# Kernel tuning notes

Hardware: AMD Instinct MI355X
Metric: run time of the kernel (lower is better)

Reference implementation:

```python
import jax, jax.numpy as jnp
from jax import lax


D_MODEL = 1024
BATCH = 16
SEQ = 4096
DEPTH = 2
DEC_BATCH = 2
DEC_SEQ = 16384

GRID_W = 64
HEAD_DIM = 64
NA_HEADS = 8
RW_HEADS = 8
NA_WIDTH = NA_HEADS * HEAD_DIM
RW_WIDTH = RW_HEADS * HEAD_DIM
MIX_WIDTH = NA_WIDTH + RW_WIDTH
WIN_ROWS_MAX = 8
WIN_COLS = 16
DECAY_LORA = 64
AAA_LORA = 64
GATE_LORA = 128
N_DIR = 2
RW_COLS = 3 * RW_WIDTH + N_DIR * DECAY_LORA + N_DIR * AAA_LORA + GATE_LORA
PROJ_WIDTH = 3 * NA_WIDTH + RW_COLS
D_FF = 2816
PLE_DIM = 256
NORM_EPS = 1e-6
LNX_EPS = 64e-5
DECAY_SCALE = 0.606531


def rms_norm(x, g):
    xf = x.astype(jnp.float32)
    y = xf * lax.rsqrt(jnp.mean(xf * xf, axis=-1, keepdims=True) + NORM_EPS)
    return (y * g.astype(jnp.float32)).astype(x.dtype)


def swiglu(x, wg, wu, wd):
    return (jax.nn.silu(x @ wg) * (x @ wu)) @ wd


def centred_shift_delta(u):
    prev = jnp.pad(u[:, :-1], ((0, 0), (1, 0), (0, 0)))
    nxt = jnp.pad(u[:, 1:], ((0, 0), (0, 1), (0, 0)))
    return 0.5 * (prev + nxt) - u


def neighbourhood_attention(q, k, v, rpb):
    B, T, _ = q.shape
    rows = T // GRID_W
    wr = min(WIN_ROWS_MAX, rows)
    scale = HEAD_DIM ** -0.5

    def grid(z):
        return z.reshape(B, rows, GRID_W, NA_HEADS, HEAD_DIM)

    qg = grid(q * scale)
    kg = grid(k)
    vg = grid(v)
    col = jnp.arange(GRID_W)
    col_start = jnp.clip(col - WIN_COLS // 2, 0, GRID_W - WIN_COLS)
    col_idx = col_start[:, None] + jnp.arange(WIN_COLS)[None, :]
    col_bias_idx = col_idx - col[:, None] + (WIN_COLS - 1)

    def one_row(args):
        i, q_row = args
        row_start = jnp.clip(i - wr // 2, 0, rows - wr)
        k_rows = lax.dynamic_slice_in_dim(kg, row_start, wr, axis=1)
        v_rows = lax.dynamic_slice_in_dim(vg, row_start, wr, axis=1)
        k_win = k_rows[:, :, col_idx]
        v_win = v_rows[:, :, col_idx]
        row_bias_idx = row_start + jnp.arange(wr) - i + (WIN_ROWS_MAX - 1)
        bias = rpb[:, row_bias_idx[:, None, None], col_bias_idx[None, :, :]]
        s = jnp.einsum('bjhd,bajchd->bhjac', q_row, k_win).astype(jnp.float32)
        s = s + jnp.transpose(bias, (0, 2, 1, 3)).astype(jnp.float32)[None]
        p = jax.nn.softmax(s.reshape(B, NA_HEADS, GRID_W, wr * WIN_COLS), axis=-1)
        p = p.reshape(B, NA_HEADS, GRID_W, wr, WIN_COLS).astype(v.dtype)
        return jnp.einsum('bhjac,bajchd->bjhd', p, v_win)

    o = lax.map(one_row, (jnp.arange(rows), jnp.moveaxis(qg, 1, 0)))
    return jnp.moveaxis(o, 0, 1).reshape(B, T, NA_WIDTH)


def wkv7_scan(r, w, k, v, a, b, reverse):
    T, B, H, N = r.shape

    def step(S, inp):
        r_t, w_t, k_t, v_t, a_t, b_t = inp
        sa = jnp.einsum('bhvk,bhk->bhv', S, a_t)
        S = S * w_t[:, :, None, :] + sa[..., None] * b_t[:, :, None, :] + v_t[..., None] * k_t[:, :, None, :]
        y = jnp.einsum('bhvk,bhk->bhv', S, r_t)
        return S, y

    S0 = jnp.zeros((B, H, N, N), jnp.float32)
    _, y = lax.scan(step, S0, (r, w, k, v, a, b), reverse=reverse)
    return y


def rwkv7_bidirectional(u, mu, w0, w_up, a0, a_up, g_up, k_k, k_a, r_k, lnx_w, lnx_b):
    B, T, _ = u.shape
    out_dtype = u.dtype
    u = (u + mu * centred_shift_delta(u)).astype(jnp.float32)
    r = u[..., 0:RW_WIDTH]
    k = u[..., RW_WIDTH:2 * RW_WIDTH]
    v = u[..., 2 * RW_WIDTH:3 * RW_WIDTH]
    lo = 3 * RW_WIDTH
    w_low = [u[..., lo + d * DECAY_LORA:lo + (d + 1) * DECAY_LORA] for d in range(N_DIR)]
    lo = lo + N_DIR * DECAY_LORA
    a_low = [u[..., lo + d * AAA_LORA:lo + (d + 1) * AAA_LORA] for d in range(N_DIR)]
    lo = lo + N_DIR * AAA_LORA
    g_low = u[..., lo:lo + GATE_LORA]

    def heads(z):
        return z.reshape(B, T, RW_HEADS, HEAD_DIM)

    def tmajor(z):
        return jnp.swapaxes(z, 0, 1)

    g = jax.nn.sigmoid(g_low) @ g_up.astype(jnp.float32)
    kk = heads(k * k_k)
    kk = kk / jnp.maximum(jnp.sqrt(jnp.sum(kk * kk, axis=-1, keepdims=True)), 1e-12)
    rh = heads(r)
    vh = heads(v)
    wkv = None
    bonus = None
    for d in range(N_DIR):
        z = w0[d] + jnp.tanh(w_low[d]) @ w_up[d]
        w = jnp.exp(-DECAY_SCALE * jax.nn.sigmoid(z.astype(jnp.float32)))
        a = jax.nn.sigmoid((a0[d] + a_low[d] @ a_up[d]).astype(jnp.float32))
        kd = heads(k * (1.0 + (a - 1.0) * k_a))
        ah = heads(a)
        y = wkv7_scan(tmajor(rh), tmajor(heads(w)), tmajor(kd), tmajor(vh), tmajor(-kk), tmajor(kk * ah), reverse=(d == 1))
        y = tmajor(y)
        bd = jnp.sum(rh * kd * r_k, axis=-1, keepdims=True) * vh
        wkv = y if wkv is None else wkv + y
        bonus = bd if bonus is None else bonus + bd
    mean = jnp.mean(wkv, axis=-1, keepdims=True)
    var = jnp.mean(jnp.square(wkv - mean), axis=-1, keepdims=True)
    yn = ((wkv - mean) * lax.rsqrt(var + LNX_EPS)).reshape(B, T, RW_WIDTH) * lnx_w + lnx_b
    out = (yn + bonus.reshape(B, T, RW_WIDTH)) * g
    return out.astype(out_dtype)


def encoder_trunk(x, p, w):
    h = x
    for i in range(DEPTH):
        h = h + 0.5 * swiglu(rms_norm(h, w['ffn1_norm'][i]), w['ffn1_wg'][i], w['ffn1_wu'][i], w['ffn1_wd'][i])
        n = rms_norm(h, w['mix_norm'][i])
        proj = n @ w['w_in'][i]
        q = proj[..., 0:NA_WIDTH]
        k = proj[..., NA_WIDTH:2 * NA_WIDTH]
        v = proj[..., 2 * NA_WIDTH:3 * NA_WIDTH]
        y_na = neighbourhood_attention(q, k, v, w['na_rpb'][i])
        y_rw = rwkv7_bidirectional(proj[..., 3 * NA_WIDTH:], w['rw_mu'][i], w['rw_w0'][i], w['rw_w_up'][i],
                                   w['rw_a0'][i], w['rw_a_up'][i], w['rw_g_up'][i], w['rw_k_k'][i],
                                   w['rw_k_a'][i], w['rw_r_k'][i], w['rw_lnx_w'][i], w['rw_lnx_b'][i])
        h = h + jnp.concatenate([y_na, y_rw], axis=-1) @ w['w_out'][i]
        h = h + 0.5 * swiglu(rms_norm(h, w['ffn2_norm'][i]), w['ffn2_wg'][i], w['ffn2_wu'][i], w['ffn2_wd'][i])
        gate = jax.nn.sigmoid(rms_norm(h, w['ple_norm'][i]) @ w['ple_gate'][i])
        h = h + gate * (p[i] @ w['ple_up'][i])
    return rms_norm(h, w['final_norm'])


def setup_inputs(seed: int = 0) -> dict:
    key = jax.random.key(seed)
    ks = jax.random.split(key, 40)
    f32 = jnp.float32

    def nrm(k, shape, scale):
        return jax.random.normal(k, shape, f32) * scale

    L = DEPTH
    return {
        'x_prompt': nrm(ks[0], (BATCH, SEQ, D_MODEL), 1.0),
        'x_sample': nrm(ks[1], (DEC_BATCH, DEC_SEQ, D_MODEL), 1.0),
        'p_prompt': nrm(ks[2], (DEPTH, BATCH, SEQ, PLE_DIM), 1.0),
        'p_sample': nrm(ks[3], (DEPTH, DEC_BATCH, DEC_SEQ, PLE_DIM), 1.0),
        'ffn1_norm': 1.0 + nrm(ks[4], (L, D_MODEL), 0.05),
        'ffn1_wg': nrm(ks[5], (L, D_MODEL, D_FF), D_MODEL ** -0.5),
        'ffn1_wu': nrm(ks[6], (L, D_MODEL, D_FF), D_MODEL ** -0.5),
        'ffn1_wd': nrm(ks[7], (L, D_FF, D_MODEL), D_FF ** -0.5),
        'mix_norm': 1.0 + nrm(ks[8], (L, D_MODEL), 0.05),
        'w_in': nrm(ks[9], (L, D_MODEL, PROJ_WIDTH), D_MODEL ** -0.5),
        'na_rpb': nrm(ks[10], (L, NA_HEADS, 2 * WIN_ROWS_MAX - 1, 2 * WIN_COLS - 1), 0.5),
        'rw_mu': jax.random.uniform(ks[11], (L, RW_COLS), f32),
        'rw_w0': -1.0 + nrm(ks[12], (L, N_DIR, RW_WIDTH), 1.5),
        'rw_w_up': nrm(ks[13], (L, N_DIR, DECAY_LORA, RW_WIDTH), 0.5 * DECAY_LORA ** -0.5),
        'rw_a0': nrm(ks[14], (L, N_DIR, RW_WIDTH), 0.5),
        'rw_a_up': nrm(ks[15], (L, N_DIR, AAA_LORA, RW_WIDTH), 0.5 * AAA_LORA ** -0.5),
        'rw_g_up': nrm(ks[16], (L, GATE_LORA, RW_WIDTH), GATE_LORA ** -0.5),
        'rw_k_k': 0.85 + nrm(ks[17], (L, RW_WIDTH), 0.05),
        'rw_k_a': 1.0 + nrm(ks[18], (L, RW_WIDTH), 0.05),
        'rw_r_k': nrm(ks[19], (L, RW_HEADS, HEAD_DIM), 0.1),
        'rw_lnx_w': 1.0 + nrm(ks[20], (L, RW_WIDTH), 0.05),
        'rw_lnx_b': nrm(ks[21], (L, RW_WIDTH), 0.01),
        'w_out': nrm(ks[22], (L, MIX_WIDTH, D_MODEL), MIX_WIDTH ** -0.5),
        'ffn2_norm': 1.0 + nrm(ks[23], (L, D_MODEL), 0.05),
        'ffn2_wg': nrm(ks[24], (L, D_MODEL, D_FF), D_MODEL ** -0.5),
        'ffn2_wu': nrm(ks[25], (L, D_MODEL, D_FF), D_MODEL ** -0.5),
        'ffn2_wd': nrm(ks[26], (L, D_FF, D_MODEL), D_FF ** -0.5),
        'ple_norm': 1.0 + nrm(ks[27], (L, D_MODEL), 0.05),
        'ple_gate': nrm(ks[28], (L, D_MODEL, D_MODEL), D_MODEL ** -0.5),
        'ple_up': nrm(ks[29], (L, PLE_DIM, D_MODEL), PLE_DIM ** -0.5),
        'final_norm': 1.0 + nrm(ks[30], (D_MODEL,), 0.05),
    }


def reference(x_prompt, x_sample, p_prompt, p_sample, ffn1_norm, ffn1_wg, ffn1_wu, ffn1_wd, mix_norm, w_in,
              na_rpb, rw_mu, rw_w0, rw_w_up, rw_a0, rw_a_up, rw_g_up, rw_k_k, rw_k_a, rw_r_k, rw_lnx_w,
              rw_lnx_b, w_out, ffn2_norm, ffn2_wg, ffn2_wu, ffn2_wd, ple_norm, ple_gate, ple_up, final_norm):
    weights = dict(ffn1_norm=ffn1_norm, ffn1_wg=ffn1_wg, ffn1_wu=ffn1_wu, ffn1_wd=ffn1_wd, mix_norm=mix_norm,
                   w_in=w_in, na_rpb=na_rpb, rw_mu=rw_mu, rw_w0=rw_w0, rw_w_up=rw_w_up, rw_a0=rw_a0,
                   rw_a_up=rw_a_up, rw_g_up=rw_g_up, rw_k_k=rw_k_k, rw_k_a=rw_k_a, rw_r_k=rw_r_k,
                   rw_lnx_w=rw_lnx_w, rw_lnx_b=rw_lnx_b, w_out=w_out, ffn2_norm=ffn2_norm, ffn2_wg=ffn2_wg,
                   ffn2_wu=ffn2_wu, ffn2_wd=ffn2_wd, ple_norm=ple_norm, ple_gate=ple_gate, ple_up=ple_up,
                   final_norm=final_norm)
    y_prompt = encoder_trunk(x_prompt, p_prompt, weights)
    y_sample = encoder_trunk(x_sample, p_sample, weights)
    return (y_prompt, y_sample)
```

## Files before the change

### kernel.hip

```cpp
#include <hip/hip_runtime.h>
#include <hip/hip_cooperative_groups.h>
#include <cstdio>
#include <cstdint>
namespace cg = cooperative_groups;
#ifndef PHM
#define PHM 0xFFFF
#endif
#define PH(k) ((PHM >> (k)) & 1)

#define LAS __attribute__((address_space(3)))
typedef _Float16 h16;
typedef _Float16 h16x2 __attribute__((ext_vector_type(2)));
typedef _Float16 h16x4 __attribute__((ext_vector_type(4)));
typedef _Float16 h16x8 __attribute__((ext_vector_type(8)));
typedef float f32x2 __attribute__((ext_vector_type(2)));
typedef float f32x4 __attribute__((ext_vector_type(4)));
typedef unsigned u32x2 __attribute__((ext_vector_type(2)));
typedef unsigned u32x4 __attribute__((ext_vector_type(4)));
typedef unsigned u32x4a __attribute__((ext_vector_type(4), may_alias));

constexpr int D = 1024, FF = 2816, MP = 65536, MS = 32768, M = MP + MS, TP = 4096, TS = 16384, PLE = 256;
constexpr int NPROJ = 3584;
constexpr int NTHREADS = 512, NWAVES = 8;
constexpr int LDS_BYTES = 147456;
constexpr size_t MiB = 1u << 20;
constexpr size_t WS_CTR = 256;
constexpr size_t WS_W = 1 * MiB;
constexpr size_t WS_SSA = 46 * MiB;
constexpr size_t WS_SSB = 52 * MiB;
constexpr size_t REG_P = 58 * MiB, REG_S = 682 * MiB, WS_END = 994 * MiB;
constexpr size_t OFF_H16 = 0;
constexpr size_t OFF_MIX = 2048;
constexpr size_t OFF_KNA = 4096, OFF_VNA = 5120, OFF_RR = 6144, OFF_RK = 7168, OFF_RV = 8192;
constexpr size_t OFF_LOWS = 9216;
constexpr size_t OFF_ACT = 2048;
constexpr size_t OFF_P16 = 7680;
constexpr size_t OFF_PU = 2048;
constexpr size_t OFF_H16B = 7680;
constexpr size_t OFF_YB = 0, OFF_BSC = 1024;
constexpr size_t OFF_END = 9984;
static_assert(REG_P + OFF_END * MP <= REG_S && REG_S + OFF_END * MS <= WS_END, "group regions");
__device__ __forceinline__ unsigned char* gbuf(unsigned char* ws, int g, size_t off, size_t stride) {
    const size_t reg = g ? REG_S : REG_P, rows = g ? (size_t)MS : (size_t)MP, row0 = g ? (size_t)MP : 0;
    return ws + (reg + off * rows - row0 * stride);
}
#define GB_H16(g)  ((h16*)gbuf(ws, g, OFF_H16, 2048))
#define GB_H16B(g) ((h16*)gbuf(ws, g, OFF_H16B, 2048))
#define GB_MIX(g)  ((h16*)gbuf(ws, g, OFF_MIX, 2048))
#define GB_KNA(g)  ((h16*)gbuf(ws, g, OFF_KNA, 1024))
#define GB_VNA(g)  ((h16*)gbuf(ws, g, OFF_VNA, 1024))
#define GB_RR(g)   ((h16*)gbuf(ws, g, OFF_RR, 1024))
#define GB_RK(g)   ((h16*)gbuf(ws, g, OFF_RK, 1024))
#define GB_RV(g)   ((h16*)gbuf(ws, g, OFF_RV, 1024))
#define GB_LOWS(g) ((h16*)gbuf(ws, g, OFF_LOWS, 768))
#define GB_ACT(g)  ((h16*)gbuf(ws, g, OFF_ACT, 5632))
#define GB_P16(g)  ((h16*)gbuf(ws, g, OFF_P16, 512))
#define GB_PU(g)   ((h16*)gbuf(ws, g, OFF_PU, 2048))
#define GB_YB(g)   ((h16*)gbuf(ws, g, OFF_YB, 1024))
#define GB_BSC(g)  ((float*)gbuf(ws, g, OFF_BSC, 64))
constexpr size_t W_FFN1U = 0;
constexpr size_t W_FFN1D = W_FFN1U + (size_t)5632 * 1024;
constexpr size_t W_IN = W_FFN1D + (size_t)1024 * 2816;
constexpr size_t W_OUT = W_IN + (size_t)3584 * 1024;
constexpr size_t W_FFN2U = W_OUT + (size_t)1024 * 1024;
constexpr size_t W_FFN2D = W_FFN2U + (size_t)5632 * 1024;
constexpr size_t W_GATE = W_FFN2D + (size_t)1024 * 2816;
constexpr size_t W_UP = W_GATE + (size_t)1024 * 1024;
constexpr size_t W_ENDE = W_UP + (size_t)1024 * 256;
static_assert(WS_W + W_ENDE * 2 <= WS_SSA, "weights fit");

enum { I_XP = 0, I_XS, I_PP, I_PS, I_F1N, I_F1G, I_F1U, I_F1D, I_MIXN, I_WIN, I_RPB, I_MU, I_W0, I_WUP, I_A0, I_AUP, I_GUP, I_KK, I_KA, I_RK, I_LNW, I_LNB,
       I_WOUT, I_F2N, I_F2G, I_F2U, I_F2D, I_PLEN, I_PLEG, I_PLEU, I_FINAL, N_IN };
struct Args { const float* in[N_IN]; float* out; unsigned char* ws; };

__device__ __forceinline__ float wave_sum(float v) {
#pragma unroll
    for (int o = 1; o < 64; o <<= 1) v += __shfl_xor(v, o);
    return v;
}
__device__ __forceinline__ unsigned pk2h(float a, float b) { h16x2 p = {(h16)a, (h16)b}; return __builtin_bit_cast(unsigned, p); }
__device__ __forceinline__ h16x2 as_h2(unsigned u) { return __builtin_bit_cast(h16x2, u); }
__device__ __forceinline__ float dot2h(unsigned a, h16x2 b, float c) { return __builtin_amdgcn_fdot2(as_h2(a), b, c, false); }
__device__ __forceinline__ float dot8(u32x4 a, u32x4 b, float c) { const unsigned a0 = a[0], a1 = a[1], a2 = a[2], a3 = a[3], b0 = b[0], b1 = b[1], b2 = b[2], b3 = b[3];
    c = __builtin_amdgcn_fdot2(as_h2(a0), as_h2(b0), c, false); c = __builtin_amdgcn_fdot2(as_h2(a1), as_h2(b1), c, false); c = __builtin_amdgcn_fdot2(as_h2(a2), as_h2(b2), c, false); c = __builtin_amdgcn_fdot2(as_h2(a3), as_h2(b3), c, false); return c; }
__device__ __forceinline__ float dot8w(u32x4 a, h16x2 w0, h16x2 w1, h16x2 w2, h16x2 w3, float c) { const unsigned a0 = a[0], a1 = a[1], a2 = a[2], a3 = a[3];
    c = __builtin_amdgcn_fdot2(as_h2(a0), w0, c, false); c = __builtin_amdgcn_fdot2(as_h2(a1), w1, c, false); c = __builtin_amdgcn_fdot2(as_h2(a2), w2, c, false); c = __builtin_amdgcn_fdot2(as_h2(a3), w3, c, false); return c; }
__device__ __forceinline__ float fma_mix_lo(float p, unsigned v, float o) { asm("v_fma_mix_f32 %0, %1, %2, %0 op_sel_hi:[0,1,0]" : "+v"(o) : "v"(p), "v"(v)); return o; }
__device__ __forceinline__ float fma_mix_hi(float p, unsigned v, float o) { asm("v_fma_mix_f32 %0, %1, %2, %0 op_sel:[0,1,0] op_sel_hi:[0,1,0]" : "+v"(o) : "v"(p), "v"(v)); return o; }
__device__ __forceinline__ float sigmoidf_(float x) { return __builtin_amdgcn_rcpf(1.0f + __expf(-x)); }
__device__ __forceinline__ float row_rstd(const float* ss, int row) {
    const f32x4* p = (const f32x4*)(ss + (size_t)row * 16);
    const f32x4 a = p[0], b = p[1], c = p[2], d = p[3];
    const float s = ((a.x + a.y) + (a.z + a.w)) + ((b.x + b.y) + (b.z + b.w)) + ((c.x + c.y) + (c.z + c.w)) + ((d.x + d.y) + (d.z + d.w));
    return __builtin_amdgcn_rsqf(s * (1.0f / 1024.0f) + 1e-6f);
}
template <int CTRL> __device__ __forceinline__ float dpp_f(float v) { return __builtin_bit_cast(float, __builtin_amdgcn_update_dpp(0, __builtin_bit_cast(int, v), CTRL, 0xF, 0xF, true)); }
__device__ __forceinline__ float row16_sum(float v) {
    v += dpp_f<0xB1>(v);
    v += dpp_f<0x4E>(v);
    v += dpp_f<0x141>(v);
    v += dpp_f<0x140>(v);
    return v;
}
__device__ __forceinline__ void grid_sync(cg::grid_group& grid) {
    asm volatile("s_waitcnt vmcnt(0) lgkmcnt(0)" ::: "memory"); grid.sync();
    __builtin_amdgcn_fence(__ATOMIC_ACQUIRE, "agent"); asm volatile("s_waitcnt vmcnt(0)" ::: "memory"); }

namespace pg8 {
constexpr int BM = 256, BK = 64, HALF = 128, HTB = HALF * BK * 2, STAGE_BYTES = 8 * HTB, NXCD = 8, WGM = 8;
__host__ __device__ __forceinline__ int lds_byte(int r, int c) { const int st = (r >> 4) * 2 + (c >> 5), rr = r & 15, cc = c & 31, ob = rr * 64 + cc * 2; return st * 1024 + (ob ^ (((ob >> 9) & 1) << 5)); }
__host__ __device__ __forceinline__ void stage_rc(int b, int& R, int& C) { const int st = b / 1024, sb = b % 1024, swz = sb ^ (((sb >> 9) & 1) << 5); R = (st >> 1) * 16 + swz / 64; C = (st & 1) * 32 + (swz % 64) / 2; }
__host__ __device__ __forceinline__ int perm32(int rho) { const int n = rho >> 4, i = rho & 15; return 8 * (i >> 2) + 4 * n + (i & 3); }
struct Unit { int pm, pn; };
struct Gemm { const h16* A; const h16* Bt; int M, N, K, lda; };
struct StaticOrder {
    int nM, nN, nwg, G, c, pm0;
    __device__ void init(int M_, int N_, int G_, int c_, int pm0_) { nM = M_ / BM; nN = N_ / BM; nwg = nM * nN; G = G_; c = c_; pm0 = pm0_; }
    __device__ bool next(int i, Unit& u) const {
        const long L = (long)i * G + c; if (L >= nwg) return false;
        int wgid = (int)L; { const int q = nwg / NXCD, r = nwg % NXCD, xcd = wgid % NXCD, off = wgid / NXCD; wgid = (xcd < r ? xcd * (q + 1) : r * (q + 1) + (xcd - r) * q) + off; }
        const int nig = WGM * nN, gid = wgid / nig, fm = gid * WGM, gsz = (nM - fm) < WGM ? (nM - fm) : WGM;
        u.pm = pm0 + fm + ((wgid % nig) % gsz); u.pn = (wgid % nig) / gsz; return true;
    }
};
typedef f32x4 Acc[2][2][4][2];

template <class Epi>
__device__ __forceinline__ void gemm_phase(LAS unsigned char* lds, const Gemm g, const StaticOrder& S, const Epi& E, const int tid) {
    const int wid = __builtin_amdgcn_readfirstlane(tid >> 6), lane = tid & 63, wr = wid >> 2, wc = wid & 3, fr = lane & 15, fq = lane >> 4;
    const int K = g.K, nt = K / BK, lda = g.lda;
    unsigned voffA[2], voffB[2];
#pragma unroll
    for (int i = 0; i < 2; ++i) { int R, C; stage_rc(tid * 16 + i * 8192, R, C); const int Rb = Epi::PERM ? ((R & ~31) + perm32(R & 31)) : R;
        voffA[i] = (unsigned)(R * lda + C) * 2u; voffB[i] = (unsigned)(Rb * K + C) * 2u; }
    const size_t kstep = (size_t)(BK * 2);
    const size_t hstepA = (size_t)HALF * lda * 2, hstepB = (size_t)HALF * K * 2;
    const size_t tstepA = 2 * hstepA, tstepB = 2 * hstepB;
    const unsigned ldsw = (unsigned)wid * 1024u;
    const int aoff = lds_byte(wr * 64 + fr, fq * 8), boff = lds_byte(wc * 32 + fr, fq * 8);
#define PG8_SA(b, h) (((b) * 2 + (h)) * HTB)
#define PG8_SB(b, h) ((4 + (b) * 2 + (h)) * HTB)
#define PG8_STAGE(bufoff, gbase, voff) do { _Pragma("unroll") for (int _i = 0; _i < 2; ++_i) \
        __builtin_amdgcn_global_load_lds((const unsigned*)((const char*)(gbase) + (voff)[_i]), (LAS unsigned*)(lds + (bufoff) + ldsw + _i * 8192), 16, 0, 0); } while (0)
#define PG8_LDA(dst, b, h) do { _Pragma("unroll") for (int m = 0; m < 4; ++m) _Pragma("unroll") for (int k = 0; k < 2; ++k) dst[m][k] = *(const LAS h16x8*)(lds + PG8_SA(b, h) + aoff + m * 2048 + k * 1024); } while (0)
#define PG8_LDB(dst, b, h) do { _Pragma("unroll") for (int n = 0; n < 2; ++n) _Pragma("unroll") for (int k = 0; k < 2; ++k) dst[n][k] = *(const LAS h16x8*)(lds + PG8_SB(b, h) + boff + n * 2048 + k * 1024); } while (0)
#define PG8_MMA(ai, bj, At, Bt) do { __builtin_amdgcn_s_setprio(1); _Pragma("unroll") for (int m = 0; m < 4; ++m) _Pragma("unroll") for (int n = 0; n < 2; ++n) _Pragma("unroll") for (int k = 0; k < 2; ++k) \
        acc[ai][bj][m][n] = __builtin_amdgcn_mfma_f32_16x16x32_f16(Bt[n][k], At[m][k], acc[ai][bj][m][n], 0, 0, 0); __builtin_amdgcn_s_setprio(0); } while (0)
#define PG8_WAIT_V(n) asm volatile("s_waitcnt vmcnt(" #n ")" ::: "memory")
#define PG8_WAIT_L(n) asm volatile("s_waitcnt lgkmcnt(" #n ")" ::: "memory")
#define PG8_BAR __builtin_amdgcn_s_barrier()
#define PG8_SCHED __builtin_amdgcn_sched_barrier(0)
    Unit cur, nxt; int ui = 0;
    if (!S.next(0, cur)) return;
    f32x4 acc[2][2][4][2];
#pragma unroll
    for (int a = 0; a < 2; ++a)
#pragma unroll
        for (int b = 0; b < 2; ++b)
#pragma unroll
            for (int m = 0; m < 4; ++m)
#pragma unroll
                for (int n = 0; n < 2; ++n) acc[a][b][m][n] = (f32x4){0.f, 0.f, 0.f, 0.f};
    h16x8 At[4][2], B0[2][2], B1[2][2];
    const char* cA = (const char*)g.A + (size_t)cur.pm * tstepA; const char* cB = (const char*)g.Bt + (size_t)cur.pn * tstepB;
    PG8_STAGE(PG8_SB(0, 0), cB, voffB); PG8_STAGE(PG8_SB(0, 1), cB + hstepB, voffB); PG8_STAGE(PG8_SA(0, 0), cA, voffA); PG8_STAGE(PG8_SA(0, 1), cA + hstepA, voffA);
    if (wr == 1) PG8_BAR;
    PG8_WAIT_V(2); PG8_BAR;
// ... 149 lines not shown
                asm volatile("" ::: "memory");
            }
    }
};
}

__device__ __forceinline__ void convert_matrix(const float* W, int K, int N, const float* gamma, h16* WT, int mode, LAS float* scr, int gw, int NGW, int lane) {
    const int nblk = N / 32, nitems = (K / 64) * nblk;
    for (int item = gw; item < nitems; item += NGW) {
        const int kb = item / nblk, nb = item % nblk, k0 = 64 * kb, n0 = 32 * nb;
        const int drow0 = (mode == 0) ? n0 : ((n0 >> 7) * 256 + (n0 & 127) + (mode == 2 ? 128 : 0));
#pragma unroll 8
        for (int i = 0; i < 32; ++i) { const int kk = 2 * i + (lane >> 5); float v = W[(size_t)(k0 + kk) * N + n0 + (lane & 31)]; if (gamma) v *= gamma[k0 + kk]; scr[kk * 33 + (lane & 31)] = v; }
        asm volatile("s_waitcnt lgkmcnt(0)" ::: "memory");
        const int c = lane & 7;
#pragma unroll
        for (int j = 0; j < 4; ++j) { const int n = (lane >> 3) + 8 * j; const LAS float* s = scr + (8 * c) * 33 + n;
            u32x4 o; o.x = pk2h(s[0 * 33], s[1 * 33]); o.y = pk2h(s[2 * 33], s[3 * 33]); o.z = pk2h(s[4 * 33], s[5 * 33]); o.w = pk2h(s[6 * 33], s[7 * 33]);
            *(u32x4*)(WT + (size_t)(drow0 + n) * K + k0 + 8 * c) = o; }
        asm volatile("s_waitcnt lgkmcnt(0)" ::: "memory");
    }
}

__device__ __forceinline__ void phase_convert(const Args& a, int layer, LAS unsigned char* lds, int tid, int lane, int wave, int bid, int G) {
    LAS float* scr = (LAS float*)(lds + wave * 16384);
    const int gw = bid * NWAVES + wave, NGW = G * NWAVES;
    h16* W = (h16*)(a.ws + WS_W);
    const size_t l = (size_t)layer;
    convert_matrix(a.in[I_F1G] + l * D * FF, D, FF, a.in[I_F1N] + l * D, W + W_FFN1U, 1, scr, gw, NGW, lane);
    convert_matrix(a.in[I_F1U] + l * D * FF, D, FF, a.in[I_F1N] + l * D, W + W_FFN1U, 2, scr, gw, NGW, lane);
    convert_matrix(a.in[I_F1D] + l * FF * D, FF, D, nullptr, W + W_FFN1D, 0, scr, gw, NGW, lane);
    convert_matrix(a.in[I_WIN] + l * D * 3456, D, 3456, a.in[I_MIXN] + l * D, W + W_IN, 0, scr, gw, NGW, lane);
    convert_matrix(a.in[I_WOUT] + l * D * D, D, D, nullptr, W + W_OUT, 0, scr, gw, NGW, lane);
    convert_matrix(a.in[I_F2G] + l * D * FF, D, FF, a.in[I_F2N] + l * D, W + W_FFN2U, 1, scr, gw, NGW, lane);
    convert_matrix(a.in[I_F2U] + l * D * FF, D, FF, a.in[I_F2N] + l * D, W + W_FFN2U, 2, scr, gw, NGW, lane);
    convert_matrix(a.in[I_F2D] + l * FF * D, FF, D, nullptr, W + W_FFN2D, 0, scr, gw, NGW, lane);
    convert_matrix(a.in[I_PLEG] + l * D * D, D, D, a.in[I_PLEN] + l * D, W + W_GATE, 0, scr, gw, NGW, lane);
    convert_matrix(a.in[I_PLEU] + l * PLE * D, PLE, D, nullptr, W + W_UP, 0, scr, gw, NGW, lane);
    { u32x4* z = (u32x4*)(W + W_IN + (size_t)3456 * 1024); const int n16 = 128 * 1024 * 2 / 16;
      for (int i = bid * NTHREADS + tid; i < n16; i += G * NTHREADS) z[i] = (u32x4){0u, 0u, 0u, 0u}; }
    if (layer == 0) {
        unsigned char* ws = a.ws; h16* Hp = GB_H16B(0); h16* Hs = GB_H16B(1); float* ss = (float*)(a.ws + WS_SSB);
        for (int m = gw; m < M; m += NGW) {
            h16* H = (m < MP) ? Hp : Hs;
            const float* xr = (m < MP) ? a.in[I_XP] + (size_t)m * D : a.in[I_XS] + (size_t)(m - MP) * D;
            const f32x4* x4 = (const f32x4*)xr + lane; float s = 0.f;
            u32x2* o = (u32x2*)(H + (size_t)m * D) + lane;
#pragma unroll
            for (int j = 0; j < 4; ++j) { const f32x4 v = x4[64 * j]; s += (v.x * v.x + v.y * v.y) + (v.z * v.z + v.w * v.w); u32x2 w; w.x = pk2h(v.x, v.y); w.y = pk2h(v.z, v.w); o[64 * j] = w; }
            s = wave_sum(s);
            if (lane < 16) ss[(size_t)m * 16 + lane] = (lane == 0) ? s : 0.f;
        }
    }
}

__device__ __forceinline__ void convert_p(const Args& a, int layer, int g, int nb, int cb, int tid) {
    unsigned char* ws = a.ws; const int rows = g ? MS : MP, row0 = g ? MP : 0;
    u32x2* o = (u32x2*)(GB_P16(g) + (size_t)row0 * PLE);
    const f32x4* p = (const f32x4*)((g ? a.in[I_PS] + (size_t)layer * MS * PLE : a.in[I_PP] + (size_t)layer * MP * PLE));
    const int N4 = rows * PLE / 4;
    for (int i = cb * NTHREADS + tid; i < N4; i += nb * NTHREADS) { const f32x4 v = p[i]; u32x2 w; w.x = pk2h(v.x, v.y); w.y = pk2h(v.z, v.w); o[i] = w; }
}

constexpr int NA_PITCH = 144;
constexpr int NA_VOFF = 512 * NA_PITCH;
constexpr int NA_PP = 67;
__device__ __forceinline__ void na_item(const Args& a, int layer, int item, LAS unsigned char* lds, int tid, int lane, int wave) {
    int tok0, i, rows;
    if (item < 1024) { tok0 = (item >> 6) * TP; i = item & 63; rows = 64; } else { const int it2 = item - 1024; tok0 = MP + (it2 >> 8) * TS; i = it2 & 255; rows = 256; }
    int rs = i - 4; rs = rs < 0 ? 0 : (rs > rows - 8 ? rows - 8 : rs);
    unsigned char* ws = a.ws; const int g = item < 1024 ? 0 : 1;
    h16* MIX = GB_MIX(g); const h16* KNA = GB_KNA(g); const h16* VNA = GB_VNA(g);
    const float* rpb = a.in[I_RPB] + (size_t)layer * 8 * 15 * 31;
    const int wtok0 = tok0 + rs * 64;
    const int j = lane, aw = wave;
    const int tokq = tok0 + i * 64 + j;
    int cs = j - 8; cs = cs < 0 ? 0 : (cs > 48 ? 48 : cs);
#pragma unroll 1
    for (int h = 0; h < 8; ++h) {
#pragma unroll
        for (int it = 0; it < 8; ++it) { const int key = (tid >> 3) + 64 * it, ch = tid & 7;
            const u32x4 kv = *(const u32x4*)(KNA + (size_t)(wtok0 + key) * 512 + h * 64 + ch * 8);
            const u32x4 vv = *(const u32x4*)(VNA + (size_t)(wtok0 + key) * 512 + h * 64 + ch * 8);
            *(LAS u32x4*)(lds + key * NA_PITCH + ch * 16) = kv; *(LAS u32x4*)(lds + NA_VOFF + key * NA_PITCH + ch * 16) = vv; }
        u32x4 qv[8];
#pragma unroll
        for (int c = 0; c < 8; ++c) qv[c] = *(const u32x4*)(MIX + (size_t)tokq * 1024 + h * 64 + c * 8);
        __syncthreads();
        float sc[16];
        const float* bias = rpb + ((size_t)h * 15 + (rs + aw - i + 7)) * 31 + (cs - j + 15);
#pragma unroll
        for (int c = 0; c < 16; ++c) {
            const LAS unsigned char* kp = lds + (aw * 64 + cs + c) * NA_PITCH; float s = 0.f;
#pragma unroll
            for (int c8 = 0; c8 < 8; ++c8) { const u32x4 kk = *(const LAS u32x4*)(kp + c8 * 16); s = dot8(qv[c8], kk, s); }
            sc[c] = s + bias[c];
            asm volatile("" ::: "memory");
        }
        float mx = sc[0];
#pragma unroll
        for (int c = 1; c < 16; ++c) mx = fmaxf(mx, sc[c]);
        float l = 0.f;
#pragma unroll
        for (int c = 0; c < 16; ++c) { sc[c] = __expf(sc[c] - mx); l += sc[c]; }
        float o[64];
#pragma unroll
        for (int d = 0; d < 64; ++d) o[d] = 0.f;
#pragma unroll
        for (int c = 0; c < 16; ++c) {
            const LAS unsigned char* vp = lds + NA_VOFF + (aw * 64 + cs + c) * NA_PITCH; const float p = sc[c];
#pragma unroll
            for (int c8 = 0; c8 < 8; ++c8) { const u32x4 vv = *(const LAS u32x4*)(vp + c8 * 16);
#pragma unroll
                for (int e = 0; e < 4; ++e) { const unsigned ve = vv[e]; o[c8 * 8 + 2 * e] = fma_mix_lo(p, ve, o[c8 * 8 + 2 * e]); o[c8 * 8 + 2 * e + 1] = fma_mix_hi(p, ve, o[c8 * 8 + 2 * e + 1]); } }
            asm volatile("" ::: "memory");
        }
        __syncthreads();
        LAS float* part = (LAS float*)lds + (size_t)(aw * 64 + j) * NA_PP;
#pragma unroll
        for (int d = 0; d < 64; ++d) part[d] = o[d];
        part[64] = mx; part[65] = l;
        __syncthreads();
        {
            const int jq = tid & 63, e8 = tid >> 6;
            float mw[8], M_ = -3.0e38f;
#pragma unroll
            for (int w = 0; w < 8; ++w) { mw[w] = ((const LAS float*)lds)[(size_t)(w * 64 + jq) * NA_PP + 64]; M_ = fmaxf(M_, mw[w]); }
            float L = 0.f, ov[8];
#pragma unroll
            for (int e = 0; e < 8; ++e) ov[e] = 0.f;
#pragma unroll
            for (int w = 0; w < 8; ++w) { const float f = __expf(mw[w] - M_); const LAS float* pw = (const LAS float*)lds + (size_t)(w * 64 + jq) * NA_PP; L += f * pw[65];
#pragma unroll
                for (int e = 0; e < 8; ++e) ov[e] += f * pw[e8 * 8 + e]; }
            const float inv = 1.0f / L;
            u32x4 w4; w4.x = pk2h(ov[0] * inv, ov[1] * inv); w4.y = pk2h(ov[2] * inv, ov[3] * inv); w4.z = pk2h(ov[4] * inv, ov[5] * inv); w4.w = pk2h(ov[6] * inv, ov[7] * inv);
            *(u32x4*)(MIX + (size_t)(tok0 + i * 64 + jq) * 1024 + h * 64 + e8 * 8) = w4;
        }
        __syncthreads();
    }
}

__device__ __forceinline__ float shiftmix(const h16* base, size_t stride, int t, int T, float mu) {
    const float c = (float)base[0];
    const float p = (t > 0) ? (float)*(base - stride) : 0.f;
    const float n = (t < T - 1) ? (float)*(base + stride) : 0.f;
    return c + mu * (0.5f * (p + n) - c);
}
constexpr int SC_CH = 32;
constexpr int SC_OPB = SC_CH * 6 * 64 * 4;
constexpr int SC_YOFF = 2 * SC_OPB;
constexpr int SC_YB = SC_CH * 64 * 4;
constexpr int SC_XOFF = SC_YOFF + 2 * SC_YB;
__device__ __forceinline__ float wave_sum_fast(float v) {
    v = row16_sum(v);
    { const auto r = __builtin_amdgcn_permlane16_swap(__builtin_bit_cast(unsigned, v), __builtin_bit_cast(unsigned, v), false, false);
      const unsigned r0 = r[0], r1 = r[1]; v = __builtin_bit_cast(float, r0) + __builtin_bit_cast(float, r1); }
    { const auto r = __builtin_amdgcn_permlane32_swap(__builtin_bit_cast(unsigned, v), __builtin_bit_cast(unsigned, v), false, false);
      const unsigned r0 = r[0], r1 = r[1]; v = __builtin_bit_cast(float, r0) + __builtin_bit_cast(float, r1); }
    return v;
}
__device__ __forceinline__ float mix3(h16 p, h16 c, h16 n, float mu) { const float cf = (float)c; return cf + mu * (0.5f * ((float)p + (float)n) - cf); }
struct ScanWin { h16 r[10], k[10], v[10], wl[10], al[10]; };
template <int R>
__device__ __forceinline__ void scan_flush(LAS unsigned char* lds, int cf, int pw, int lane, int d, int T, int tok0, int h, int rowbase, h16* Yf, h16* Yb) {
    const LAS float* yb = (const LAS float*)(lds + SC_YOFF + (cf & 1) * SC_YB);
    const int s = pw * 8 + (lane >> 3); const int g = cf * SC_CH + s; const int t = d ? (T - 1 - g) : g;
    if (R == 4) {
        const int r8 = (lane & 7) * 8;
        const f32x4 y0 = *(const LAS f32x4*)(yb + s * 64 + r8), y1 = *(const LAS f32x4*)(yb + s * 64 + r8 + 4);
        u32x4 w4; w4.x = pk2h(y0.x, y0.y); w4.y = pk2h(y0.z, y0.w); w4.z = pk2h(y1.x, y1.y); w4.w = pk2h(y1.z, y1.w);
        if (d == 0) *(u32x4*)(Yf + (size_t)(tok0 + t) * 1024 + 512 + h * 64 + r8) = w4; else *(u32x4*)(Yb + (size_t)(tok0 + t) * 512 + h * 64 + r8) = w4;
    } else {
        const int r4 = (lane & 7) * 4;
        const f32x4 y0 = *(const LAS f32x4*)(yb + s * 32 + r4);
        u32x2 w2; w2.x = pk2h(y0.x, y0.y); w2.y = pk2h(y0.z, y0.w);
        if (d == 0) *(u32x2*)(Yf + (size_t)(tok0 + t) * 1024 + 512 + h * 64 + rowbase + r4) = w2; else *(u32x2*)(Yb + (size_t)(tok0 + t) * 512 + h * 64 + rowbase + r4) = w2;
    }
}
template <int R>
__device__ __forceinline__ void scan_item(const Args& a, int layer, int q, int rowhalf, LAS unsigned char* lds, int tid, int lane, int wave) {
    int tok0, T, h, d;
    if (q < 32) { tok0 = MP + (q >> 4) * TS; T = TS; h = (q >> 1) & 7; d = q & 1; } else { const int q2 = q - 32; tok0 = (q2 >> 4) * TP; T = TP; h = (q2 >> 1) & 7; d = q2 & 1; }
    const int nch = T / SC_CH, rowbase = rowhalf * 16 * R;
    unsigned char* ws = a.ws; const int g = q < 32 ? 1 : 0;
    const h16* RR = GB_RR(g); const h16* RK = GB_RK(g); const h16* RV = GB_RV(g); const h16* LOWS = GB_LOWS(g);
    h16* Yf = GB_MIX(g); h16* Yb = GB_YB(g); float* BSC = GB_BSC(g);
    const size_t l = (size_t)layer;
    if (wave >= 4) {
        const int pw = wave - 4, j = lane, col = h * 64 + j;
        const float* mu = a.in[I_MU] + l * 1920;
        const float mu_r = mu[col], mu_k = mu[512 + col], mu_v = mu[1024 + col], mu_wl = mu[1536 + d * 64 + j], mu_al = mu[1536 + 128 + d * 64 + j];
        const float k_k = a.in[I_KK][l * 512 + col], k_a = a.in[I_KA][l * 512 + col], r_k = a.in[I_RK][l * 512 + col];
        const float w0 = a.in[I_W0][(l * 2 + d) * 512 + col], a0 = a.in[I_A0][(l * 2 + d) * 512 + col];
        h16x2 wup[32], aup[32];
        { const float* wu = a.in[I_WUP] + ((l * 2 + d) * 64) * 512 + col; const float* au = a.in[I_AUP] + ((l * 2 + d) * 64) * 512 + col;
#pragma unroll
          for (int i2 = 0; i2 < 32; ++i2) { const float w0_ = wu[0], w1_ = wu[512], a0_ = au[0], a1_ = au[512]; wu += 1024; au += 1024; asm volatile("" : "+v"(wu), "+v"(au));
              wup[i2] = (h16x2){(h16)w0_, (h16)w1_}; aup[i2] = (h16x2){(h16)a0_, (h16)a1_}; } }
        LAS unsigned char* xsb = lds + SC_XOFF + pw * 2048;
        ScanWin cur, nxt;
#define SCAN_LOAD_WIN(W_, cp_) do { const int g0_ = (cp_) * SC_CH + pw * 8; \
            _Pragma("unroll") for (int w = 0; w < 10; ++w) { const int tt = d ? (T - 1 - g0_) + 1 - w : g0_ - 1 + w; const bool ok = (tt >= 0) && (tt < T); const size_t tok = (size_t)(tok0 + (ok ? tt : 0)); \
                const h16 z_ = (h16)0.f; const h16 r_ = RR[tok * 512 + col], k_ = RK[tok * 512 + col], v_ = RV[tok * 512 + col], wl_ = LOWS[tok * 384 + d * 64 + j], al_ = LOWS[tok * 384 + 128 + d * 64 + j]; \
                W_.r[w] = ok ? r_ : z_; W_.k[w] = ok ? k_ : z_; W_.v[w] = ok ? v_ : z_; W_.wl[w] = ok ? wl_ : z_; W_.al[w] = ok ? al_ : z_; } } while (0)
        SCAN_LOAD_WIN(cur, 0);
        for (int c = -1; c < nch; ++c) {
            if (c >= 1) scan_flush<R>(lds, c - 1, pw, lane, d, T, tok0, h, rowbase, Yf, Yb);
            if (c + 1 < nch) {
                const int cp = c + 1; LAS float* op = (LAS float*)(lds + (cp & 1) * SC_OPB);
                if (c + 2 < nch) SCAN_LOAD_WIN(nxt, c + 2);
#pragma unroll
                for (int s8 = 0; s8 < 8; ++s8) {
                    const int s = pw * 8 + s8; const int g = cp * SC_CH + s; const int t = d ? (T - 1 - g) : g; const size_t tok = (size_t)(tok0 + t);
                    const float wl = mix3(cur.wl[s8], cur.wl[s8 + 1], cur.wl[s8 + 2], mu_wl);
                    const float al = mix3(cur.al[s8], cur.al[s8 + 1], cur.al[s8 + 2], mu_al);
                    const float rr = mix3(cur.r[s8], cur.r[s8 + 1], cur.r[s8 + 2], mu_r);
                    const float kk0 = mix3(cur.k[s8], cur.k[s8 + 1], cur.k[s8 + 2], mu_k);
                    const float vv = mix3(cur.v[s8], cur.v[s8 + 1], cur.v[s8 + 2], mu_v);
                    const float e2 = __expf(2.0f * wl); const float th = 1.0f - 2.0f * __builtin_amdgcn_rcpf(e2 + 1.0f);
                    LAS h16* xs = (LAS h16*)(xsb + s8 * 256);
                    xs[j] = (h16)th; xs[64 + j] = (h16)al;
                    float z = w0, az = a0;
#pragma unroll
                    for (int c8 = 0; c8 < 8; ++c8) { const u32x4 xw = *(const LAS u32x4a*)((const LAS unsigned char*)xs + c8 * 16), xa = *(const LAS u32x4a*)((const LAS unsigned char*)xs + 128 + c8 * 16);
                        z = dot8w(xw, wup[c8 * 4 + 0], wup[c8 * 4 + 1], wup[c8 * 4 + 2], wup[c8 * 4 + 3], z);
                        az = dot8w(xa, aup[c8 * 4 + 0], aup[c8 * 4 + 1], aup[c8 * 4 + 2], aup[c8 * 4 + 3], az); }
                    const float wdec = __expf(-0.606531f * sigmoidf_(z)); const float av = sigmoidf_(az);
                    float kk = kk0 * k_k; const float n2 = wave_sum_fast(kk * kk); kk = kk * __builtin_amdgcn_rcpf(fmaxf(__builtin_amdgcn_sqrtf(n2), 1e-12f));
                    const float kd = kk0 * (1.0f + (av - 1.0f) * k_a); const float bb = kk * av;
                    const float bs = wave_sum_fast(rr * kd * r_k);
                    if (lane == 0 && rowhalf == 0) BSC[(tok * 8 + h) * 2 + d] = bs;
                    LAS float* o = op + s * 384 + j;
                    o[0] = -kk; o[64] = wdec; o[128] = bb; o[192] = kd; o[256] = rr; o[320] = vv;
                }
                cur = nxt;
            }
            __syncthreads();
        }
        scan_flush<R>(lds, nch - 1, pw, lane, d, T, tok0, h, rowbase, Yf, Yb);
#undef SCAN_LOAD_WIN
    } else {
        constexpr int RL = R / 2;
        const int ri = lane >> 3, ci = lane & 7;
        const int yrow = wave * 8 * RL + ri * RL, vrow = rowbase + yrow;
        f32x2 S[RL][4];
#pragma unroll
        for (int i = 0; i < RL; ++i)
#pragma unroll
            for (int c2 = 0; c2 < 4; ++c2) S[i][c2] = (f32x2){0.f, 0.f};
        typedef float vecR __attribute__((ext_vector_type(RL)));
        __syncthreads();
        for (int c = 0; c < nch; ++c) {
            const LAS f32x4* op = (const LAS f32x4*)(lds + (c & 1) * SC_OPB);
            LAS float* yb = (LAS float*)(lds + SC_YOFF + (c & 1) * SC_YB);
            f32x4 a0 = op[2 * ci], a1 = op[2 * ci + 1], w0 = op[16 + 2 * ci], w1 = op[17 + 2 * ci], b0 = op[32 + 2 * ci], b1 = op[33 + 2 * ci];
            f32x4 k0 = op[48 + 2 * ci], k1 = op[49 + 2 * ci], r0 = op[64 + 2 * ci], r1 = op[65 + 2 * ci]; vecR v4 = *(const LAS vecR*)((const LAS float*)op + 320 + vrow);
#pragma unroll 2
            for (int s = 0; s < SC_CH; ++s) {
                const int sn = (s + 1 < SC_CH) ? s + 1 : s; const LAS f32x4* on = op + sn * 96;
                const f32x4 na0 = on[2 * ci], na1 = on[2 * ci + 1], nw0 = on[16 + 2 * ci], nw1 = on[17 + 2 * ci], nb0 = on[32 + 2 * ci], nb1 = on[33 + 2 * ci];
                const f32x4 nk0 = on[48 + 2 * ci], nk1 = on[49 + 2 * ci], nr0 = on[64 + 2 * ci], nr1 = on[65 + 2 * ci]; const vecR nv4 = *(const LAS vecR*)((const LAS float*)on + 320 + vrow);
                const f32x2 av[4] = {{a0.x, a0.y}, {a0.z, a0.w}, {a1.x, a1.y}, {a1.z, a1.w}}, wv[4] = {{w0.x, w0.y}, {w0.z, w0.w}, {w1.x, w1.y}, {w1.z, w1.w}};
                const f32x2 bv[4] = {{b0.x, b0.y}, {b0.z, b0.w}, {b1.x, b1.y}, {b1.z, b1.w}}, kv[4] = {{k0.x, k0.y}, {k0.z, k0.w}, {k1.x, k1.y}, {k1.z, k1.w}};
                const f32x2 rv[4] = {{r0.x, r0.y}, {r0.z, r0.w}, {r1.x, r1.y}, {r1.z, r1.w}};
                float sa[RL];
#pragma unroll
                for (int i = 0; i < RL; ++i) { f32x2 p = S[i][0] * av[0]; p = S[i][1] * av[1] + p; p = S[i][2] * av[2] + p; p = S[i][3] * av[3] + p;
                    float t = p.x + p.y; t += dpp_f<0xB1>(t); t += dpp_f<0x4E>(t); t += dpp_f<0x141>(t); sa[i] = t; }
                vecR y;
#pragma unroll
                for (int i = 0; i < RL; ++i) { const f32x2 sa2 = {sa[i], sa[i]}, v2 = {v4[i], v4[i]};
#pragma unroll
                    for (int c2 = 0; c2 < 4; ++c2) S[i][c2] = S[i][c2] * wv[c2] + sa2 * bv[c2] + v2 * kv[c2];
                    f32x2 p = S[i][0] * rv[0]; p = S[i][1] * rv[1] + p; p = S[i][2] * rv[2] + p; p = S[i][3] * rv[3] + p;
                    float t = p.x + p.y; t += dpp_f<0xB1>(t); t += dpp_f<0x4E>(t); t += dpp_f<0x141>(t); y[i] = t; }
                if (ci == 0) *(LAS vecR*)(yb + s * (32 * RL) + yrow) = y;
                a0 = na0; a1 = na1; w0 = nw0; w1 = nw1; b0 = nb0; b1 = nb1; k0 = nk0; k1 = nk1; r0 = nr0; r1 = nr1; v4 = nv4;
            }
            __syncthreads();
        }
    }
}

__device__ __forceinline__ void rwpost_tile(const Args& a, int layer, int tile, LAS unsigned char* lds, int tid, int lane, int wave, const h16x2 (&gup)[64]) {
    const size_t l = (size_t)layer; const int col = tid, h = wave;
    const int m0 = tile * 64; int tok0s, T; if (m0 < MP) { T = TP; tok0s = (m0 / TP) * TP; } else { T = TS; tok0s = MP + ((m0 - MP) / TS) * TS; }
    unsigned char* ws = a.ws; const int g = m0 < MP ? 0 : 1;
    const h16* LOWS = GB_LOWS(g); const h16* RV = GB_RV(g); h16* MIX = GB_MIX(g); const h16* Yb = GB_YB(g); const float* BSC = GB_BSC(g);
    const float* mu = a.in[I_MU] + l * 1920;
    LAS h16* G = (LAS h16*)lds;
    { const int c = tid & 127; const float mug = mu[1536 + 256 + c];
#pragma unroll 4
      for (int e = tid; e < 64 * 128; e += NTHREADS) { const int tk = e >> 7; const int m = m0 + tk; const int t = m - tok0s;
        const float gl = shiftmix(LOWS + (size_t)m * 384 + 256 + c, 384, t, T, mug); G[e] = (h16)sigmoidf_(gl); } }
    const float mu_v = mu[1024 + col], lw = a.in[I_LNW][l * 512 + col], lb = a.in[I_LNB][l * 512 + col];
    __syncthreads();
#pragma unroll 1
    for (int tk0 = 0; tk0 < 64; tk0 += 8) {
        h16 ym[8], yb[8], rv[10]; float b0[8], b1[8];
#pragma unroll
        for (int w = 0; w < 10; ++w) { const int m = m0 + tk0 - 1 + w; const int t = m - tok0s; const bool ok = (t >= 0) && (t < T); const h16 v = RV[(size_t)(ok ? m : m0) * 512 + col]; rv[w] = ok ? v : (h16)0.f; }
#pragma unroll
        for (int jj = 0; jj < 8; ++jj) { const size_t m = (size_t)(m0 + tk0 + jj); ym[jj] = MIX[m * 1024 + 512 + col]; yb[jj] = Yb[m * 512 + col]; b0[jj] = BSC[(m * 8 + h) * 2]; b1[jj] = BSC[(m * 8 + h) * 2 + 1]; }
#pragma unroll
        for (int jj = 0; jj < 8; ++jj) {
            const int tk = tk0 + jj; const size_t m = (size_t)(m0 + tk);
            float gg = 0.f;
#pragma unroll
            for (int c8 = 0; c8 < 16; ++c8) { const u32x4 x = *(const LAS u32x4a*)((const LAS unsigned char*)G + tk * 256 + c8 * 16);
                gg = dot8w(x, gup[c8 * 4 + 0], gup[c8 * 4 + 1], gup[c8 * 4 + 2], gup[c8 * 4 + 3], gg); }
            const float wkv = (float)ym[jj] + (float)yb[jj];
            const float mean = wave_sum_fast(wkv) * (1.0f / 64.0f); const float dv = wkv - mean; const float var = wave_sum_fast(dv * dv) * (1.0f / 64.0f);
            const float yn = dv * __builtin_amdgcn_rsqf(var + 64e-5f) * lw + lb;
            const float vv = mix3(rv[jj], rv[jj + 1], rv[jj + 2], mu_v);
            MIX[m * 1024 + 512 + col] = (h16)((yn + (b0[jj] + b1[jj]) * vv) * gg);
        }
    }
    __syncthreads();
}

#define STAGE_ARGS const Args& args, int layer, int g, int nb, int cb, LAS unsigned char* lds
#define FRESH_TID int tid = threadIdx.x; asm volatile("" : "+v"(tid)); const int lane = tid & 63, wave = __builtin_amdgcn_readfirstlane(tid >> 6); (void)lane; (void)wave;
__device__ __forceinline__ int g_rows(int g) { return g ? MS : MP; }
__device__ __forceinline__ int g_pm0(int g) { return g ? MP / 256 : 0; }
template <class Epi> __device__ __forceinline__ void run_gemm(LAS unsigned char* lds, const h16* A, int lda, const h16* Bt, int N, int K, int g, int nb, int cb, const Epi& E, int tid) {
    pg8::Gemm gm{A, Bt, g_rows(g), N, K, lda}; pg8::StaticOrder S; S.init(g_rows(g), N, nb, cb, g_pm0(g)); pg8::gemm_phase(lds, gm, S, E, tid);
}
__device__ __forceinline__ void st_ffn_up(STAGE_ARGS, int which) {
    FRESH_TID unsigned char* ws = args.ws; const h16* W = (const h16*)(ws + WS_W);
    pg8::EpiSwiglu E{GB_ACT(g), (const float*)(ws + (which ? WS_SSA : WS_SSB))};
    run_gemm(lds, which ? GB_H16(g) : GB_H16B(g), D, W + (which ? W_FFN2U : W_FFN1U), 2 * FF, D, g, nb, cb, E, tid);
}
__device__ __forceinline__ void st_ffn_down(STAGE_ARGS, int which) {
    FRESH_TID unsigned char* ws = args.ws; const h16* W = (const h16*)(ws + WS_W); float* out = args.out;
    const bool first = (which == 0 && layer == 0);
    const float* rp = first ? args.in[I_XP] : (const float*)out; const float* rsm = first ? args.in[I_XS] - (size_t)MP * D : (const float*)out;
    pg8::EpiResid E{rp, rsm, out, GB_H16(g), (float*)(ws + WS_SSA), 0.5f};
    run_gemm(lds, GB_ACT(g), FF, W + (which ? W_FFN2D : W_FFN1D), D, FF, g, nb, cb, E, tid);
}
__device__ __forceinline__ void st_win(STAGE_ARGS) {
    FRESH_TID unsigned char* ws = args.ws; const h16* W = (const h16*)(ws + WS_W);
    pg8::EpiProj E{GB_MIX(g), GB_KNA(g), (size_t)512 * g_rows(g), GB_LOWS(g), (const float*)(ws + WS_SSA)};
    run_gemm(lds, GB_H16(g), D, W + W_IN, NPROJ, D, g, nb, cb, E, tid);
}
__device__ __forceinline__ void st_wout(STAGE_ARGS) {
    FRESH_TID unsigned char* ws = args.ws; const h16* W = (const h16*)(ws + WS_W); float* out = args.out;
    pg8::EpiResid E{out, out, out, GB_H16(g), (float*)(ws + WS_SSA), 1.0f};
    run_gemm(lds, GB_MIX(g), D, W + W_OUT, D, D, g, nb, cb, E, tid);
}
__device__ __forceinline__ void st_pu(STAGE_ARGS) {
    FRESH_TID unsigned char* ws = args.ws; const h16* W = (const h16*)(ws + WS_W);
    int kpu = PLE; asm volatile("" : "+s"(kpu));
    pg8::EpiPU E{GB_PU(g)};
    run_gemm(lds, GB_P16(g), kpu, W + W_UP, D, kpu, g, nb, cb, E, tid);
}
__device__ __forceinline__ void st_ple(STAGE_ARGS) {
    FRESH_TID unsigned char* ws = args.ws; const h16* W = (const h16*)(ws + WS_W); float* out = args.out;
    pg8::EpiPle E{out, GB_H16B(g), (float*)(ws + WS_SSB), (const float*)(ws + WS_SSA), GB_PU(g)};
    run_gemm(lds, GB_H16(g), D, W + W_GATE, D, D, g, nb, cb, E, tid);
}
__device__ __forceinline__ void st_rwpost(STAGE_ARGS) {
    FRESH_TID const int t0 = g ? MP / 64 : 0, nt = g_rows(g) / 64;
    h16x2 gup[64];
    { const float* gu = args.in[I_GUP] + (size_t)layer * 128 * 512 + tid;
#pragma unroll
      for (int i2 = 0; i2 < 64; ++i2) { const float g0 = gu[0], g1 = gu[512]; gu += 1024; asm volatile("" : "+v"(gu)); gup[i2] = (h16x2){(h16)g0, (h16)g1}; } }
    for (int tile = cb; tile < nt; tile += nb) rwpost_tile(args, layer, t0 + tile, lds, tid, lane, wave, gup);
}
__device__ __forceinline__ void st_convp(STAGE_ARGS) { FRESH_TID convert_p(args, layer, g, nb, cb, tid); }

__device__ __forceinline__ void sub_sync(unsigned* ctr, unsigned target) {
    asm volatile("s_waitcnt vmcnt(0) lgkmcnt(0)" ::: "memory");
    __syncthreads();
    if (threadIdx.x == 0) {
        __builtin_amdgcn_fence(__ATOMIC_RELEASE, "agent"); asm volatile("s_waitcnt vmcnt(0)" ::: "memory");
        __hip_atomic_fetch_add(ctr, 1u, __ATOMIC_RELAXED, __HIP_MEMORY_SCOPE_AGENT);
        while (__hip_atomic_load(ctr, __ATOMIC_RELAXED, __HIP_MEMORY_SCOPE_AGENT) < target) __builtin_amdgcn_s_sleep(2);
    }
    __syncthreads();
// ... 86 lines not shown
```

Baseline: 18.92 ms.

## Compute scan decay/a LoRA up-projections with MFMA instead of per-lane dot8

The per-token decay and a-gate LoRA up-projections (64x64 per head) in the scan producer waves were computed with per-lane dot8 loops over LDS-broadcast inputs. They now batch the 8 tokens of each wave and run 16x16x32 f16 MFMAs against B fragments held in registers. Results are staged through a new LDS region and read back per lane. This cuts VALU work in the scan prologue but adds LDS round trips and a restructured three-phase loop, and rows 8-15 of the MFMA tile are padding, so half of each MFMA's output is wasted.

```diff
diff --git a/kernel.hip b/kernel.hip
--- a/kernel.hip
+++ b/kernel.hip
@@ -13,6 +13,7 @@
 typedef _Float16 h16x2 __attribute__((ext_vector_type(2)));
 typedef _Float16 h16x4 __attribute__((ext_vector_type(4)));
 typedef _Float16 h16x8 __attribute__((ext_vector_type(8)));
+typedef _Float16 h16x8a __attribute__((ext_vector_type(8), may_alias));
 typedef float f32x2 __attribute__((ext_vector_type(2)));
 typedef float f32x4 __attribute__((ext_vector_type(4)));
 typedef unsigned u32x2 __attribute__((ext_vector_type(2)));
@@ -468,6 +469,8 @@
 constexpr int SC_YOFF = 2 * SC_OPB;
 constexpr int SC_YB = SC_CH * 64 * 4;
 constexpr int SC_XOFF = SC_YOFF + 2 * SC_YB;
+constexpr int SC_ZOFF = SC_XOFF + 8192;
+static_assert(SC_ZOFF + 4 * 4096 <= LDS_BYTES, "scan LDS");
 __device__ __forceinline__ float wave_sum_fast(float v) {
     v = row16_sum(v);
     { const auto r = __builtin_amdgcn_permlane16_swap(__builtin_bit_cast(unsigned, v), __builtin_bit_cast(unsigned, v), false, false);
@@ -509,11 +512,19 @@
         const float mu_r = mu[col], mu_k = mu[512 + col], mu_v = mu[1024 + col], mu_wl = mu[1536 + d * 64 + j], mu_al = mu[1536 + 128 + d * 64 + j];
         const float k_k = a.in[I_KK][l * 512 + col], k_a = a.in[I_KA][l * 512 + col], r_k = a.in[I_RK][l * 512 + col];
         const float w0 = a.in[I_W0][(l * 2 + d) * 512 + col], a0 = a.in[I_A0][(l * 2 + d) * 512 + col];
-        h16x2 wup[32], aup[32];
-        { const float* wu = a.in[I_WUP] + ((l * 2 + d) * 64) * 512 + col; const float* au = a.in[I_AUP] + ((l * 2 + d) * 64) * 512 + col;
-#pragma unroll
-          for (int i2 = 0; i2 < 32; ++i2) { const float w0_ = wu[0], w1_ = wu[512], a0_ = au[0], a1_ = au[512]; wu += 1024; au += 1024; asm volatile("" : "+v"(wu), "+v"(au));
-              wup[i2] = (h16x2){(h16)w0_, (h16)w1_}; aup[i2] = (h16x2){(h16)a0_, (h16)a1_}; } }
+        h16x8 bw[4][2], ba[4][2];
+        { const int n = lane & 15, kg = lane >> 4;
+          const float* wu = a.in[I_WUP] + ((l * 2 + d) * 64 + 8 * kg) * 512 + h * 64 + n; const float* au = a.in[I_AUP] + ((l * 2 + d) * 64 + 8 * kg) * 512 + h * 64 + n;
+#pragma unroll
+          for (int ks = 0; ks < 2; ++ks) {
+#pragma unroll
+              for (int e = 0; e < 8; ++e) {
+                  const float w_0 = wu[0], w_1 = wu[16], w_2 = wu[32], w_3 = wu[48], a_0 = au[0], a_1 = au[16], a_2 = au[32], a_3 = au[48];
+                  wu += 512; au += 512; asm volatile("" : "+v"(wu), "+v"(au));
+                  bw[0][ks][e] = (h16)w_0; bw[1][ks][e] = (h16)w_1; bw[2][ks][e] = (h16)w_2; bw[3][ks][e] = (h16)w_3;
+                  ba[0][ks][e] = (h16)a_0; ba[1][ks][e] = (h16)a_1; ba[2][ks][e] = (h16)a_2; ba[3][ks][e] = (h16)a_3; }
+              wu += 24 * 512; au += 24 * 512; asm volatile("" : "+v"(wu), "+v"(au)); } }
+        LAS float* zl = (LAS float*)(lds + SC_ZOFF + pw * 4096);
         LAS unsigned char* xsb = lds + SC_XOFF + pw * 2048;
         ScanWin cur, nxt;
 #define SCAN_LOAD_WIN(W_, cp_) do { const int g0_ = (cp_) * SC_CH + pw * 8; \
@@ -528,20 +539,37 @@
                 if (c + 2 < nch) SCAN_LOAD_WIN(nxt, c + 2);
 #pragma unroll
                 for (int s8 = 0; s8 < 8; ++s8) {
-                    const int s = pw * 8 + s8; const int g = cp * SC_CH + s; const int t = d ? (T - 1 - g) : g; const size_t tok = (size_t)(tok0 + t);
                     const float wl = mix3(cur.wl[s8], cur.wl[s8 + 1], cur.wl[s8 + 2], mu_wl);
                     const float al = mix3(cur.al[s8], cur.al[s8 + 1], cur.al[s8 + 2], mu_al);
+                    const float e2 = __expf(2.0f * wl); const float th = 1.0f - 2.0f * __builtin_amdgcn_rcpf(e2 + 1.0f);
+                    LAS h16* xs = (LAS h16*)(xsb + s8 * 256);
+                    xs[j] = (h16)th; xs[64 + j] = (h16)al;
+                }
+                {
+                    const LAS unsigned char* xr = xsb + (lane & 7) * 256 + (lane >> 4) * 16;
+                    const h16x8 xw0 = *(const LAS h16x8a*)(xr), xw1 = *(const LAS h16x8a*)(xr + 64), xa0 = *(const LAS h16x8a*)(xr + 128), xa1 = *(const LAS h16x8a*)(xr + 192);
+                    f32x4 accw[4], acca[4];
+#pragma unroll
+                    for (int nt = 0; nt < 4; ++nt) {
+                        accw[nt] = __builtin_amdgcn_mfma_f32_16x16x32_f16(xw0, bw[nt][0], (f32x4){0.f, 0.f, 0.f, 0.f}, 0, 0, 0);
+                        accw[nt] = __builtin_amdgcn_mfma_f32_16x16x32_f16(xw1, bw[nt][1], accw[nt], 0, 0, 0);
+                        acca[nt] = __builtin_amdgcn_mfma_f32_16x16x32_f16(xa0, ba[nt][0], (f32x4){0.f, 0.f, 0.f, 0.f}, 0, 0, 0);
+                        acca[nt] = __builtin_amdgcn_mfma_f32_16x16x32_f16(xa1, ba[nt][1], acca[nt], 0, 0, 0); }
+                    if (lane < 32) {
+                        LAS float* zw = zl + (4 * (lane >> 4)) * 64 + (lane & 15);
+#pragma unroll
+                        for (int nt = 0; nt < 4; ++nt)
+#pragma unroll
+                            for (int r = 0; r < 4; ++r) { zw[r * 64 + 16 * nt] = accw[nt][r]; zw[512 + r * 64 + 16 * nt] = acca[nt][r]; }
+                    }
+                }
+#pragma unroll
+                for (int s8 = 0; s8 < 8; ++s8) {
+                    const int s = pw * 8 + s8; const int g = cp * SC_CH + s; const int t = d ? (T - 1 - g) : g; const size_t tok = (size_t)(tok0 + t);
                     const float rr = mix3(cur.r[s8], cur.r[s8 + 1], cur.r[s8 + 2], mu_r);
                     const float kk0 = mix3(cur.k[s8], cur.k[s8 + 1], cur.k[s8 + 2], mu_k);
                     const float vv = mix3(cur.v[s8], cur.v[s8 + 1], cur.v[s8 + 2], mu_v);
-                    const float e2 = __expf(2.0f * wl); const float th = 1.0f - 2.0f * __builtin_amdgcn_rcpf(e2 + 1.0f);
-                    LAS h16* xs = (LAS h16*)(xsb + s8 * 256);
-                    xs[j] = (h16)th; xs[64 + j] = (h16)al;
-                    float z = w0, az = a0;
-#pragma unroll
-                    for (int c8 = 0; c8 < 8; ++c8) { const u32x4 xw = *(const LAS u32x4a*)((const LAS unsigned char*)xs + c8 * 16), xa = *(const LAS u32x4a*)((const LAS unsigned char*)xs + 128 + c8 * 16);
-                        z = dot8w(xw, wup[c8 * 4 + 0], wup[c8 * 4 + 1], wup[c8 * 4 + 2], wup[c8 * 4 + 3], z);
-                        az = dot8w(xa, aup[c8 * 4 + 0], aup[c8 * 4 + 1], aup[c8 * 4 + 2], aup[c8 * 4 + 3], az); }
+                    const float z = w0 + zl[s8 * 64 + j], az = a0 + zl[512 + s8 * 64 + j];
                     const float wdec = __expf(-0.606531f * sigmoidf_(z)); const float av = sigmoidf_(az);
                     float kk = kk0 * k_k; const float n2 = wave_sum_fast(kk * kk); kk = kk * __builtin_amdgcn_rcpf(fmaxf(__builtin_amdgcn_sqrtf(n2), 1e-12f));
                     const float kd = kk0 * (1.0f + (av - 1.0f) * k_a); const float bb = kk * av;
```

After: 18.32 ms. 1.03x faster.
